# Optimization experiments

Measured on AMD Instinct MI355X. Metric: run time of the kernel, lower is better.

Reference implementation:

```python
import math
import jax
import jax.numpy as jnp
from jax import lax

D_MODEL = 2048
BATCH = 2
SEQ = 16384
DEPTH = 2

GRID_W = 64
CTX_LEN = 256
ROPE_THETA = 10000.0
Q_BLOCK = 128
NORM_EPS = 1e-6
NEG_INF = -1e30

N_BRANCHES = 4
BRANCH_WIDTH = D_MODEL // 4
MLSTM_HEADS = 4
MLSTM_DV = BRANCH_WIDTH // MLSTM_HEADS
MLSTM_DK = MLSTM_DV // 2
MLSTM_CHUNK = 128
DIFF_HEADS = 4
DIFF_D = BRANCH_WIDTH // (2 * DIFF_HEADS)
SWA_HEADS = 8
SWA_KV_HEADS = 2
SWA_D = BRANCH_WIDTH // SWA_HEADS
SWA_WINDOW = 128
GQA_HEADS = 4
GQA_KV_HEADS = 2
GQA_D = BRANCH_WIDTH // GQA_HEADS
FFN_HIDDEN = -(-8 * D_MODEL // (3 * 256)) * 256

IN_SPLITS = (
    MLSTM_HEADS * MLSTM_DK,
    MLSTM_HEADS * MLSTM_DK,
    MLSTM_HEADS * MLSTM_DV,
    MLSTM_HEADS * MLSTM_DV,
    4 * MLSTM_HEADS,
    DIFF_HEADS * 2 * DIFF_D,
    DIFF_HEADS * 2 * DIFF_D,
    DIFF_HEADS * 2 * DIFF_D,
    SWA_HEADS * SWA_D,
    SWA_KV_HEADS * SWA_D,
    SWA_KV_HEADS * SWA_D,
    GQA_HEADS * GQA_D,
    GQA_KV_HEADS * GQA_D,
    GQA_KV_HEADS * GQA_D,
    N_BRANCHES * D_MODEL,
)
D_IN = sum(IN_SPLITS)


def rms_norm(x, g):
    xf = x.astype(jnp.float32)
    y = xf * lax.rsqrt(jnp.mean(xf * xf, axis=-1, keepdims=True) + NORM_EPS)
    return (y * g.astype(jnp.float32)).astype(x.dtype)


def modulate(h, shift, scale):
    return h * (1 + scale) + shift


def split_cols(p):
    offsets = []
    acc = 0
    for s in IN_SPLITS[:-1]:
        acc += s
        offsets.append(acc)
    return jnp.split(p, offsets, axis=-1)


def axial_rope_tables(rows, head_dim):
    row = jnp.repeat(jnp.arange(rows, dtype=jnp.float32), GRID_W)
    col = jnp.tile(jnp.arange(GRID_W, dtype=jnp.float32), rows)
    n_freq = head_dim // 4
    inv = ROPE_THETA ** (-jnp.arange(n_freq, dtype=jnp.float32) / n_freq)
    ang = jnp.stack([row[:, None] * inv, col[:, None] * inv], axis=1)
    return jnp.cos(ang), jnp.sin(ang)


def apply_rope(x, cos, sin):
    b, n, h, d = x.shape
    xr = x.reshape(b, n, h, 2, 2, d // 4)
    x1, x2 = xr[..., 0, :], xr[..., 1, :]
    c = cos[None, :, None].astype(x.dtype)
    s = sin[None, :, None].astype(x.dtype)
    return jnp.stack([x1 * c - x2 * s, x2 * c + x1 * s], axis=-2).reshape(b, n, h, d)


def dense_gqa(q, k, v, sink=None):
    b, nq, hq, d = q.shape
    hkv, dv = k.shape[2], v.shape[-1]
    g = hq // hkv
    nb = nq // Q_BLOCK
    qb = q.reshape(b, nb, Q_BLOCK, hkv, g, d).transpose(1, 0, 2, 3, 4, 5)
    scale = d ** -0.5

    def block(qblk):
        s = jnp.einsum("bqhgd,bkhd->bhgqk", qblk, k).astype(jnp.float32) * scale
        if sink is not None:
            sk = jnp.broadcast_to(sink.astype(jnp.float32).reshape(1, hkv, g, 1, 1), s.shape[:-1] + (1,))
            p = jax.nn.softmax(jnp.concatenate([s, sk], axis=-1), axis=-1)[..., :-1]
        else:
            p = jax.nn.softmax(s, axis=-1)
        return jnp.einsum("bhgqk,bkhd->bqhgd", p.astype(v.dtype), v)

    o = lax.map(block, qb)
    return o.transpose(1, 0, 2, 3, 4, 5).reshape(b, nq, hq, dv)


def window_attention(q, k, v, k_ctx, v_ctx, sink):
    b, n, hq, d = q.shape
    hkv = k.shape[2]
    g = hq // hkv
    nb = n // Q_BLOCK
    nc = k_ctx.shape[1]
    span = Q_BLOCK + 2 * SWA_WINDOW
    pad = ((0, 0), (SWA_WINDOW, SWA_WINDOW), (0, 0), (0, 0))
    k_pad = jnp.pad(k, pad)
    v_pad = jnp.pad(v, pad)
    qb = q.reshape(b, nb, Q_BLOCK, hkv, g, d).transpose(1, 0, 2, 3, 4, 5)
    scale = d ** -0.5
    sink_l = sink.astype(jnp.float32).reshape(1, hkv, g, 1, 1)

    def block(args):
        j, qblk = args
        start = j * Q_BLOCK
        kb = lax.dynamic_slice_in_dim(k_pad, start, span, axis=1)
        vb = lax.dynamic_slice_in_dim(v_pad, start, span, axis=1)
        qpos = start + jnp.arange(Q_BLOCK)
        kpos = start - SWA_WINDOW + jnp.arange(span)
        valid = (jnp.abs(qpos[:, None] - kpos[None, :]) <= SWA_WINDOW) & (kpos[None, :] >= 0) & (kpos[None, :] < n)
        s_band = jnp.einsum("bqhgd,bkhd->bhgqk", qblk, kb).astype(jnp.float32) * scale
        s_band = jnp.where(valid, s_band, NEG_INF)
        s_ctx = jnp.einsum("bqhgd,bkhd->bhgqk", qblk, k_ctx).astype(jnp.float32) * scale
        s_sink = jnp.broadcast_to(sink_l, s_ctx.shape[:-1] + (1,))
        p = jax.nn.softmax(jnp.concatenate([s_ctx, s_band, s_sink], axis=-1), axis=-1).astype(v.dtype)
        return (jnp.einsum("bhgqk,bkhd->bqhgd", p[..., :nc], v_ctx)
                + jnp.einsum("bhgqk,bkhd->bqhgd", p[..., nc:nc + span], vb))

    o = lax.map(block, (jnp.arange(nb), qb))
    return o.transpose(1, 0, 2, 3, 4, 5).reshape(b, n, hq, v.shape[-1])


def diff_attention(q, k, v, lam):
    b, nq, h, _, d = q.shape
    nb = nq // Q_BLOCK
    qb = q.reshape(b, nb, Q_BLOCK, h, 2, d).transpose(1, 0, 2, 3, 4, 5)
    scale = d ** -0.5
    lam_f = lam.astype(jnp.float32)[None, :, None, None]

    def block(qblk):
        s = jnp.einsum("bqhmd,bkhmd->bhmqk", qblk, k).astype(jnp.float32) * scale
        p = jax.nn.softmax(s, axis=-1)
        a = p[:, :, 0] - lam_f * p[:, :, 1]
        return jnp.einsum("bhqk,bkhe->bqhe", a.astype(v.dtype), v)

    o = lax.map(block, qb)
    return o.transpose(1, 0, 2, 3, 4).reshape(b, nq, h, v.shape[-1])


def mlstm_chunked(q, k, v, ig, lf, state):
    b, n, h, dk = q.shape
    dv = v.shape[-1]
    L = MLSTM_CHUNK
    nc = n // L

    def to_chunks(a):
        a = a.astype(jnp.float32).reshape((b, nc, L, h) + a.shape[3:])
        return jnp.moveaxis(a, 2, 3).swapaxes(0, 1)

    xs = (to_chunks(q), to_chunks(k) * (dk ** -0.5), to_chunks(v), to_chunks(ig), to_chunks(lf))
    tril = jnp.tril(jnp.ones((L, L), dtype=bool))

    def step(carry, inp):
        C, nv, m = carry
        qc, kc, vc, ic, fc = inp
        bcum = jnp.cumsum(fc, axis=-1)
        dmat = bcum[..., :, None] - bcum[..., None, :] + ic[..., None, :]
        dmat = jnp.where(tril, dmat, NEG_INF)
        inter = bcum + m[..., None]
        m_t = jnp.maximum(inter, jnp.max(dmat, axis=-1))
        w_intra = jnp.exp(dmat - m_t[..., None])
        w_inter = jnp.exp(inter - m_t)
        s = jnp.einsum("bhtd,bhsd->bhts", qc, kc) * w_intra
        num = (w_inter[..., None] * jnp.einsum("bhvd,bhtd->bhtv", C, qc)
               + jnp.einsum("bhts,bhsv->bhtv", s, vc))
        den = w_inter * jnp.einsum("bhd,bhtd->bht", nv, qc) + jnp.sum(s, axis=-1)
        hout = num / jnp.maximum(jnp.abs(den), jnp.exp(-m_t))[..., None]
        b_last = bcum[..., -1]
        log_w = b_last[..., None] - bcum + ic
        m_new = jnp.maximum(b_last + m, jnp.max(log_w, axis=-1))
        decay = jnp.exp(b_last + m - m_new)
        w_s = jnp.exp(log_w - m_new[..., None])
        C_new = decay[..., None, None] * C + jnp.einsum("bhs,bhsv,bhsd->bhvd", w_s, vc, kc)
        n_new = decay[..., None] * nv + jnp.einsum("bhs,bhsd->bhd", w_s, kc)
        return (C_new, n_new, m_new), hout

    state, hs = lax.scan(step, state, xs)
    hs = jnp.moveaxis(hs.swapaxes(0, 1), 2, 3).reshape(b, n, h, dv)
    return hs.astype(v.dtype), state


def mlstm_mixer(pc, pl, gate_b, norm_g, ctx_out):
    def prep(p):
        q, k, v, o, gt = p
        b, n = q.shape[:2]
        q = q.reshape(b, n, MLSTM_HEADS, MLSTM_DK)
        k = k.reshape(b, n, MLSTM_HEADS, MLSTM_DK)
        v = v.reshape(b, n, MLSTM_HEADS, MLSTM_DV)
        gt = gt.astype(jnp.float32).reshape(b, n, 4, MLSTM_HEADS) + gate_b.astype(jnp.float32)
        fwd = (q, k, v, gt[:, :, 0], jax.nn.log_sigmoid(gt[:, :, 1]))
        bwd = tuple(jnp.flip(a, axis=1) for a in (q, k, v, gt[:, :, 2], jax.nn.log_sigmoid(gt[:, :, 3])))
        return fwd, bwd, o

    fc, bc, oc = prep(pc)
    fl, bl, ol = prep(pl)
    b = ol.shape[0]
    zero = (jnp.zeros((b, MLSTM_HEADS, MLSTM_DV, MLSTM_DK), jnp.float32),
            jnp.zeros((b, MLSTM_HEADS, MLSTM_DK), jnp.float32),
            jnp.zeros((b, MLSTM_HEADS), jnp.float32))
    hc_f, st_f = mlstm_chunked(*fc, zero)
    hl_f, _ = mlstm_chunked(*fl, st_f)
    hc_b, st_b = mlstm_chunked(*bc, zero)
    hl_b, _ = mlstm_chunked(*bl, st_b)
    g = norm_g.reshape(MLSTM_HEADS, MLSTM_DV)

    def finish(h, o):
        bb, n = h.shape[:2]
        h = rms_norm(h, g).reshape(bb, n, MLSTM_HEADS * MLSTM_DV)
        return h * jax.nn.sigmoid(o)

    yl = finish(hl_f + jnp.flip(hl_b, axis=1), ol)
    yc = finish(hc_f + jnp.flip(hc_b, axis=1), oc) if ctx_out else None
    return yc, yl


def diff_mixer(pc, pl, lam_params, norm_g, lam_init, rope, ctx_out):
    def heads(p):
        q, k, v = p
        b, n = q.shape[:2]
        return (q.reshape(b, n, 2 * DIFF_HEADS, DIFF_D),
                k.reshape(b, n, 2 * DIFF_HEADS, DIFF_D),
                v.reshape(b, n, DIFF_HEADS, 2 * DIFF_D))

    qc, kc, vc = heads(pc)
    ql, kl, vl = heads(pl)
    ql = apply_rope(ql, *rope)
    kl = apply_rope(kl, *rope)

    def pair(a):
        return a.reshape(a.shape[0], a.shape[1], DIFF_HEADS, 2, DIFF_D)

    lp = lam_params.astype(jnp.float32)
    lam = jnp.exp(jnp.sum(lp[0] * lp[1], axis=-1)) - jnp.exp(jnp.sum(lp[2] * lp[3], axis=-1)) + lam_init
    g = norm_g.reshape(DIFF_HEADS, 2 * DIFF_D)

    def finish(o):
        b, n = o.shape[:2]
        return (rms_norm(o, g) * (1.0 - lam_init)).reshape(b, n, DIFF_HEADS * 2 * DIFF_D)

    k_all = jnp.concatenate([pair(kc), pair(kl)], axis=1)
    v_all = jnp.concatenate([vc, vl], axis=1)
    yl = finish(diff_attention(pair(ql), k_all, v_all, lam))
    yc = finish(diff_attention(pair(qc), pair(kc), vc, lam)) if ctx_out else None
    return yc, yl


def swa_mixer(pc, pl, sink, rope, ctx_out):
    def heads(p):
        q, k, v = p
        b, n = q.shape[:2]
        return (q.reshape(b, n, SWA_HEADS, SWA_D),
                k.reshape(b, n, SWA_KV_HEADS, SWA_D),
                v.reshape(b, n, SWA_KV_HEADS, SWA_D))

    qc, kc, vc = heads(pc)
    ql, kl, vl = heads(pl)
# ... rest of the reference not shown
```

## Files before the change

### kernel.hip

```cpp
#include <hip/hip_runtime.h>
#include <hip/hip_bf16.h>
#include <hip/hip_cooperative_groups.h>
#include <cstdio>
#include <cstdint>
namespace cg = cooperative_groups;

constexpr int DM = 2048, NBATCH = 2, SEQ = 16384, CTX = 256, DEPTH = 2;
constexpr int TPB = SEQ + CTX;
constexpr int MROWS = NBATCH * TPB;
constexpr int DIN = 13072, NMIX = 4880, PP = 5120;
constexpr int FF = 5632;
constexpr int C_MQ = 0, C_MK = 256, C_MV = 512, C_MO = 1024, C_MG = 1536, C_DQ = 1552, C_DK = 2064, C_DV = 2576, C_SQ = 3088, C_SK = 3600, C_SV = 3728,
              C_GQ = 3856, C_GK = 4368, C_GV = 4624;
constexpr int NCHUNK = TPB / 128;
constexpr float NORM_EPS = 1e-6f;

constexpr size_t MiB = 1u << 20;
constexpr size_t WS_MODP = 0;
constexpr size_t WS_MOD = 5 * MiB;
constexpr size_t WS_ROPE = 5 * MiB + 512 * 1024;
constexpr size_t WS_LAM = 5 * MiB + 768 * 1024;
constexpr size_t WS_MSC = 6 * MiB;
constexpr size_t WS_NST = 6 * MiB + 512 * 1024;
constexpr size_t WS_W = 8 * MiB;
// ... 413 lines not shown
  }
  SBAR(); qkt<DQK>(pB0, pB1, (bf16*)((char*)K_lds + SHM_K), qr, r32, hi, kcol0);
  finishSM(pA0, pA1, alA, l_reg, pa0, pa1, pa2, pa3); SBAR();
  pv_d0(o, vb0, pa0, pa1, pa2, pa3); partialSM<DQK>(pB0, pB1, m_reg, mnB, alB);
  __syncthreads(); RESC(alB);
  finishSM(pB0, pB1, alB, l_reg, pa0, pa1, pa2, pa3); SBAR();
  pv_d0(o, vb0 + (int)SHM_V, pa0, pa1, pa2, pa3);
  if (hi == 0) li_l[r32] = l_reg; asm volatile("s_waitcnt lgkmcnt(0)" ::: "memory");
  float rli[16];
#pragma unroll
  for (int r = 0; r < 16; ++r) rli[r] = __builtin_amdgcn_rcpf(li_l[crow(r, hi)]);
  bf16* Ow = Ob + (long)(wid * QBLK) * LDO;
#pragma unroll
  for (int r = 0; r < 16; ++r) { int orow = crow(r, hi);
    for (int d0 = 0; d0 < 4; ++d0) Ow[(long)orow * LDO + d0 * 32 + r32] = __float2bfloat16(o[d0][r] * rli[r]); }
#undef SLOAD
#undef SWRITE
#undef SWAIT
#undef RESC
}

__device__ __forceinline__ void swa_unit(const bf16* __restrict__ P, bf16* __restrict__ Y, int bb, int kvh, int qblk, bool isctx, const float* __restrict__ sinkl, char* lds) {
  constexpr float SCALE = 0.125f;
  int tid = threadIdx.x; asm volatile("" : "+v"(tid)); const int wid = tid >> 6, lane = tid & 63, r32 = lane & 31, hi = lane >> 5;
  const int head = kvh * 4 + (wid & 3), half = wid >> 2;
  bf16* V_lds = (bf16*)lds; bf16* K_lds = (bf16*)(lds + 2 * SHM_V);
  float* ws = (float*)(lds + 2 * SHM_V + 2 * SHM_K) + wid * 64; float* li_l = ws; float* al_l = ws + 32;
  const long rowq0 = (long)bb * TPB + (isctx ? 0 : CTX) + qblk * 64 + half * 32;
  const bf16* Qw = P + (rowq0 + r32) * PP + C_SQ + head * 64 + hi * 8;
  bf16x8 qr[4];
#pragma unroll
  for (int d0 = 0; d0 < 4; ++d0) qr[d0] = *reinterpret_cast<const bf16x8*>(Qw + d0 * 16);
  float m_reg = sinkl[head] * (1.f / SCALE), l_reg = 1.f; f32x16 o[2] = {};
  const int sr = tid >> 3, sc = (tid & 7) * 8, vst = v_st(sr, sc);
  const int vb0 = (int)(uintptr_t)V_lds + v_rd_base(lane);
  const int qpos = qblk * 64 + half * 32 + r32;
  const int ntile = isctx ? 4 : 9;
  for (int t = 0; t < ntile; ++t) {
    long krow; int kpos0 = 0; const bool band = (t >= 4);
    if (!band) krow = (long)bb * TPB + t * 64;
    else { kpos0 = qblk * 64 - 128 + (t - 4) * 64; if (kpos0 < 0 || kpos0 >= SEQ) continue; krow = (long)bb * TPB + CTX + kpos0; }
    __syncthreads();
    { const bf16x8 kv = *reinterpret_cast<const bf16x8*>(P + (krow + sr) * PP + C_SK + kvh * 64 + sc);
      const bf16x8 vv = *reinterpret_cast<const bf16x8*>(P + (krow + sr) * PP + C_SV + kvh * 64 + sc);
      *(bf16x8*)((char*)K_lds + KSWZ(sr, sc * 2)) = kv; *(bf16x8*)((char*)V_lds + vst) = vv; }
    __syncthreads();
    f32x16 p0, p1; float mn, alpha; bf16x8 pa0, pa1, pa2, pa3;
    qkt<64>(p0, p1, K_lds, qr, r32, hi, 0);
    if (band) {
#pragma unroll
      for (int r = 0; r < 16; ++r) { const int d0_ = qpos - (kpos0 + crow(r, hi)); if (d0_ > 128 || d0_ < -128) p0[r] = -1e30f; const int d1_ = d0_ - 32; if (d1_ > 128 || d1_ < -128) p1[r] = -1e30f; }
    }
    partialSM<64>(p0, p1, m_reg, mn, alpha);
    if (__any(alpha < 1.f)) { if (hi == 0) al_l[r32] = alpha; asm volatile("s_waitcnt lgkmcnt(0)" ::: "memory");
#pragma unroll
      for (int d = 0; d < 2; ++d)
#pragma unroll
        for (int r = 0; r < 16; ++r) o[d][r] *= al_l[crow(r, hi)]; }
    finishSM(p0, p1, alpha, l_reg, pa0, pa1, pa2, pa3); SBAR();
    pv_one<0>(o[0], vb0, pa0, pa1, pa2, pa3); pv_one<1>(o[1], vb0, pa0, pa1, pa2, pa3);
  }
  if (hi == 0) li_l[r32] = l_reg; asm volatile("s_waitcnt lgkmcnt(0)" ::: "memory");
  float rli[16];
#pragma unroll
  for (int r = 0; r < 16; ++r) rli[r] = __builtin_amdgcn_rcpf(li_l[crow(r, hi)]);
  bf16* Ow = Y + rowq0 * DM + 1024 + head * 64;
#pragma unroll
  for (int r = 0; r < 16; ++r) { const int orow = crow(r, hi);
#pragma unroll
    for (int d0 = 0; d0 < 2; ++d0) Ow[(long)orow * DM + d0 * 32 + r32] = __float2bfloat16(o[d0][r] * rli[r]); }
  __syncthreads();
}
#undef KSWZ
#undef SBAR
}

#define LAS __attribute__((address_space(3)))
#ifndef PH_MASK
#define PH_MASK 0xFFFFF
#endif
#ifndef MX_MASK
#define MX_MASK 15
#endif
typedef __hip_bfloat16 hbf16;
struct Args { const float* in[21]; float* out; unsigned char* ws; int pad0, pad1; };
struct Frame { int tid, lane, wave, G, vcu, gw, NGW; unsigned char* ws; char* lds; };

__device__ __forceinline__ Frame make_frame(unsigned char* ws, char* lds) {
    Frame F; int t = threadIdx.x; asm volatile("" : "+v"(t)); F.tid = t; F.lane = t & 63; F.wave = __builtin_amdgcn_readfirstlane(t >> 6); F.G = gridDim.x;
    { const int bx = blockIdx.x; F.vcu = (F.G % 8 == 0) ? (bx % 8) * (F.G / 8) + bx / 8 : bx; }
    F.gw = F.vcu * 8 + F.wave; F.NGW = F.G * 8; F.ws = ws; F.lds = lds; return F;
}
typedef const __attribute__((address_space(4))) Args* CArgsP0;
__device__ __forceinline__ void s0_phase(const Frame& F, CArgsP0 a) {
    float* sv = (float*)F.lds;
    float* modp = (float*)(F.ws + WS_MODP);
    const float* c = a->in[1]; const float* cctx = a->in[3]; const float* adaw = a->in[4];
    for (int it = blockIdx.x; it < 793; it += F.G) {
        if (it < 768) {
            const int l = it / 384, r = it % 384, ks = r / 24, ch = r % 24;
            __syncthreads();
            if (F.tid < 384) { const int w = F.tid >> 7, dd = F.tid & 127, d = ks * 128 + dd; const float cv = (w < 2) ? c[w * DM + d] : cctx[d]; sv[F.tid] = cv / (1.f + expf(-cv)); }
            __syncthreads();
            const int j = ch * 512 + F.tid;
            const float* W = adaw + (size_t)l * DM * 12288 + (size_t)(ks * 128) * 12288 + j;
            float a0 = 0.f, a1 = 0.f, a2 = 0.f;
#pragma unroll 8
            for (int dd = 0; dd < 128; ++dd) { const float wv = W[(size_t)dd * 12288]; a0 += sv[dd] * wv; a1 += sv[128 + dd] * wv; a2 += sv[256 + dd] * wv; }
            float* o = modp + (size_t)((l * 16 + ks) * 3) * 12288 + j;
            o[0] = a0; o[12288] = a1; o[2 * 12288] = a2;
        } else if (it < 792) {
            const int idx = (it - 768) * 512 + F.tid;
            float* tab = (float*)(F.ws + WS_ROPE);
            int pos, f, nf; float* cdst; float* sdst;
            if (idx < 4096) { pos = idx >> 4; f = idx & 15; nf = 16; cdst = tab + idx; sdst = tab + 4096 + idx; }
            else { const int i2 = idx - 4096; pos = i2 >> 5; f = i2 & 31; nf = 32; cdst = tab + 8192 + i2; sdst = tab + 16384 + i2; }
            const float inv = exp2f(-(float)f / (float)nf * 13.287712379549449f);
            const float ang = (float)pos * inv;
            double rev = (double)ang * 0.15915494309189535; rev -= floor(rev);
            const float fr = (float)rev;
            *cdst = __builtin_amdgcn_cosf(fr); *sdst = __builtin_amdgcn_sinf(fr);
        } else {
            const int l = F.wave >> 2, h = F.wave & 3; const float* lp = a->in[10] + (size_t)l * 4 * 4 * 64;
            float pa = lp[(0 * 4 + h) * 64 + F.lane] * lp[(1 * 4 + h) * 64 + F.lane], pb = lp[(2 * 4 + h) * 64 + F.lane] * lp[(3 * 4 + h) * 64 + F.lane];
            pa = wave_sum(pa); pb = wave_sum(pb);
            const float lam_init = (l == 0) ? 0.2f : 0.35550906759f;
            if (F.lane == 0) ((float*)(F.ws + WS_LAM))[l * 4 + h] = expf(pa) - expf(pb) + lam_init;
        }
    }
}

__device__ __forceinline__ int map_win(int j) { return j < NMIX ? j : -1; }
__device__ __forceinline__ int map_gate(int R) { const int pn = R >> 8, c = R & 255; const int i = 2 * (c >> 7) + ((c & 31) >> 4), oc = 64 * pn + 16 * ((c & 127) >> 5) + (c & 15); return NMIX + i * DM + oc; }
__device__ __forceinline__ int map_up(int R) { const int pn = R >> 8, c = R & 255; return (c >> 7) * FF + 128 * pn + (c & 127); }
template <int MAP> __device__ __forceinline__ void transpose_item(const float* __restrict__ W, int Nsrc, int K, bf16raw* __restrict__ WT, int kb, int nb, float* scr, int lane) {
    const int k0 = 64 * kb, n0 = 32 * nb; const int jr = n0 + (lane & 31);
    const int col = (MAP == 0) ? jr : (MAP == 1) ? map_win(jr) : (MAP == 2) ? map_gate(jr) : map_up(jr);
#pragma unroll 8
    for (int i = 0; i < 32; ++i) { const int kk = 2 * i + (lane >> 5); scr[kk * 33 + (lane & 31)] = (col >= 0) ? W[(size_t)(k0 + kk) * Nsrc + col] : 0.f; }
    asm volatile("s_waitcnt lgkmcnt(0)" ::: "memory");
    const int cch = lane & 7;
#pragma unroll
    for (int j = 0; j < 4; ++j) { const int n = (lane >> 3) + 8 * j; const float* s = scr + (8 * cch) * 33 + n;
        u32x4_t o; o.x = pk2(s[0 * 33], s[1 * 33]); o.y = pk2(s[2 * 33], s[3 * 33]); o.z = pk2(s[4 * 33], s[5 * 33]); o.w = pk2(s[6 * 33], s[7 * 33]);
        *(u32x4_t*)(WT + (size_t)(n0 + n) * K + k0 + 8 * cch) = o; }
    asm volatile("s_waitcnt lgkmcnt(0)" ::: "memory");
}
__device__ __forceinline__ void s1_phase(const Frame& F, CArgsP0 a, int l) {
    if (l == 0) {
        const float* modp = (const float*)(F.ws + WS_MODP); float* mod = (float*)(F.ws + WS_MOD); const float* adab = a->in[5];
        for (int idx = blockIdx.x * 512 + F.tid; idx < 2 * 3 * 12288; idx += F.G * 512) {
            const int l2 = idx / (3 * 12288), rem = idx - l2 * 3 * 12288, w = rem / 12288, j = rem - w * 12288;
            float s = adab[l2 * 12288 + j];
#pragma unroll
            for (int ks = 0; ks < 16; ++ks) s += modp[(size_t)((l2 * 16 + ks) * 3 + w) * 12288 + j];
            mod[idx] = s;
        }
    }
    float* scr = (float*)F.lds + F.wave * (64 * 33);
    const float* w_in = a->in[7] + (size_t)l * DM * DIN; const float* w_br = a->in[15] + (size_t)l * 4 * 512 * DM; const float* w_out = a->in[16] + (size_t)l * DM * DM;
    const float* w_up = a->in[18] + (size_t)l * DM * 2 * FF; const float* w_dn = a->in[19] + (size_t)l * FF * DM;
    constexpr int I_IN = 32 * (PP / 32), I_G = 32 * (8192 / 32), I_B = 4 * 8 * 64, I_O = 32 * 64, I_U = 32 * (2 * FF / 32), I_D = (FF / 64) * 64;
    constexpr int NITEMS = I_IN + I_G + I_B + I_O + I_U + I_D;
    for (int it = F.gw; it < NITEMS; it += F.NGW) {
        int r = it;
        if (r < I_IN) { const int nblk = PP / 32; transpose_item<1>(w_in, DIN, DM, (bf16raw*)(F.ws + WS_WIN), r / nblk, r % nblk, scr, F.lane); continue; } r -= I_IN;
        if (r < I_G) { const int nblk = 8192 / 32; transpose_item<2>(w_in, DIN, DM, (bf16raw*)(F.ws + WS_WG), r / nblk, r % nblk, scr, F.lane); continue; } r -= I_G;
        if (r < I_B) { const int i = r / 512, rr = r % 512; transpose_item<0>(w_br + (size_t)i * 512 * DM, DM, 512, (bf16raw*)(F.ws + WS_WB) + (size_t)i * DM * 512, rr / 64, rr % 64, scr, F.lane); continue; } r -= I_B;
        if (r < I_O) { transpose_item<0>(w_out, DM, DM, (bf16raw*)(F.ws + WS_WOUT), r / 64, r % 64, scr, F.lane); continue; } r -= I_O;
        if (r < I_U) { const int nblk = 2 * FF / 32; transpose_item<3>(w_up, 2 * FF, DM, (bf16raw*)(F.ws + WS_WUP), r / nblk, r % nblk, scr, F.lane); continue; } r -= I_U;
// ... 216 lines not shown
        for (int a = 0; a < 4; ++a) { rs[a] = 0.f;
#pragma unroll
            for (int e = 0; e < 8; ++e) num[a][e] = 0.f; }
        {
            const int wv16 = 16 * F.wave;
            const int sbeg = dir ? wv16 : 0, send = dir ? 128 : wv16 + 16;
#pragma unroll 1
            for (int s0 = sbeg; s0 < send; s0 += 4) {
                f32x4_t S4[4];
#pragma unroll
                for (int a = 0; a < 4; ++a) S4[a] = *(const f32x4_t*)(Ss + (4 * tg + a) * SP + s0);
#pragma unroll
                for (int ss = 0; ss < 4; ++ss) { float vf[8]; unpack8(*(const u32x4_t*)(vs + (s0 + ss) * 128 + 8 * vg), vf);
#pragma unroll
                    for (int a = 0; a < 4; ++a) { const float sv = S4[a][ss]; rs[a] += sv;
#pragma unroll
                        for (int e = 0; e < 8; ++e) num[a][e] += sv * vf[e]; } }
            }
        }
        __syncthreads();
        {
            float qc[4][8], nq[4];
#pragma unroll
            for (int a = 0; a < 4; ++a) { nq[a] = 0.f;
#pragma unroll
                for (int e = 0; e < 8; ++e) qc[a][e] = 0.f; }
#pragma unroll 1
            for (int d0 = 0; d0 < 64; d0 += 8) {
                float qf[4][8];
#pragma unroll
                for (int a = 0; a < 4; ++a) { unpack8(*(const u32x4_t*)(qs + (4 * tg + a) * 64 + d0), qf[a]);
#pragma unroll
                    for (int e = 0; e < 8; ++e) nq[a] += nst[d0 + e] * qf[a][e]; }
#pragma unroll
                for (int e = 0; e < 8; ++e) { float cf[8]; unpack8(*(const u32x4_t*)(kc + (8 * vg + e) * KP + d0), cf);
#pragma unroll
                    for (int a = 0; a < 4; ++a)
#pragma unroll
                        for (int k = 0; k < 8; ++k) qc[a][e] += cf[k] * qf[a][k]; }
            }
#pragma unroll
            for (int a = 0; a < 4; ++a) { const int t = 4 * tg + a; const float Mt = M_tok[t], winter = expf(m_prev - Mt);
                const float den = winter * nq[a] + rs[a]; const float dn = fmaxf(fabsf(den), expf(-(bc_tok[t] + Mt))); const float inv = 1.0f / dn;
#pragma unroll
                for (int e = 0; e < 8; ++e) hsum[a][e] += (winter * qc[a][e] + num[a][e]) * inv; }
        }
    }
    float gmm[8];
#pragma unroll
    for (int e = 0; e < 8; ++e) gmm[e] = ng[head * 128 + 8 * vg + e];
#pragma unroll
    for (int a = 0; a < 4; ++a) { float ss = 0.f;
#pragma unroll
        for (int e = 0; e < 8; ++e) ss += hsum[a][e] * hsum[a][e];
        ss += __shfl_xor(ss, 1); ss += __shfl_xor(ss, 2); ss += __shfl_xor(ss, 4); ss += __shfl_xor(ss, 8);
        const float rstd = 1.0f / sqrtf(ss * (1.f / 128.f) + NORM_EPS);
        const int row = r0 + 4 * tg + a; float of[8]; unpack8(*(const u32x4_t*)(P + (size_t)row * PP + C_MO + head * 128 + 8 * vg), of);
        float yv[8];
#pragma unroll
        for (int e = 0; e < 8; ++e) yv[e] = hsum[a][e] * rstd * gmm[e] * sigmoid_f(of[e]);
        *(u32x4_t*)(Y + (size_t)row * DM + head * 128 + 8 * vg) = pack8(yv); }
    (void)misc;
}

__device__ __forceinline__ void diff_post_phase(const Frame& F, const bf16raw* __restrict__ T, const float* __restrict__ lam, const float* __restrict__ g, float one_minus, bf16raw* __restrict__ Y) {
    const int h = F.lane >> 4, c8 = (F.lane & 15) * 8; const float lm = lam[h]; float gm[8];
#pragma unroll
    for (int e = 0; e < 8; ++e) gm[e] = g[h * 128 + c8 + e] * one_minus;
    for (int r = F.gw; r < MROWS; r += F.NGW) {
        float o1[8], o2[8]; unpack8(*(const u32x4_t*)(T + (size_t)r * 1024 + (2 * h) * 128 + c8), o1); unpack8(*(const u32x4_t*)(T + (size_t)r * 1024 + (2 * h + 1) * 128 + c8), o2);
        float ss = 0.f;
#pragma unroll
        for (int e = 0; e < 8; ++e) { o1[e] -= lm * o2[e]; ss += o1[e] * o1[e]; }
        ss += __shfl_xor(ss, 1); ss += __shfl_xor(ss, 2); ss += __shfl_xor(ss, 4); ss += __shfl_xor(ss, 8);
        const float rstd = 1.0f / sqrtf(ss * (1.f / 128.f) + NORM_EPS);
#pragma unroll
        for (int e = 0; e < 8; ++e) o1[e] *= rstd * gm[e];
        *(u32x4_t*)(Y + (size_t)r * DM + 512 + h * 128 + c8) = pack8(o1);
    }
}

__device__ __forceinline__ void mixer_phase(const Frame& F, CArgsP0 a, int l) {
    const hbf16* P = (const hbf16*)(F.ws + WS_P); hbf16* Yb = (hbf16*)(F.ws + WS_Y); hbf16* DT = (hbf16*)(F.ws + WS_DTMP);
    if (MX_MASK & 1) for (int k = F.vcu; k < 1536; k += F.G) {
        const int i = k >> 8, rem = k & 255, xcd = rem >> 5, idx = rem & 31;
        __syncthreads();
        if (i < 4) { const int id = xcd * 4 + i, combo = id >> 1, qb = (id & 1) * 32 + idx, bb = combo >> 3, sh = combo & 7, h = sh >> 1, m = sh & 1;
            const long rq = (long)bb * TPB + CTX + qb * 256, rk = (long)bb * TPB;
            att::attn_dense_body<64, 1024>(P + rq * PP + C_DQ + h * 128 + m * 64, P + rk * PP + C_DK + h * 128, P + rk * PP + C_DV + h * 128, DT + rq * 1024 + sh * 128, TPB, m * 64, F.lds);
        } else { const int id = xcd * 2 + (i - 4), combo = id >> 1, qb = (id & 1) * 32 + idx, bb = combo >> 2, h = combo & 3;
            const long rq = (long)bb * TPB + CTX + qb * 256, rk = (long)bb * TPB;
            att::attn_dense_body<128, DM>(P + rq * PP + C_GQ + h * 128, P + rk * PP + C_GK + (h >> 1) * 128, P + rk * PP + C_GV + (h >> 1) * 128, Yb + rq * DM + 1536 + h * 128, TPB, 0, F.lds);
        }
    }
    if (MX_MASK & 1) for (int k = F.vcu; k < 24; k += F.G) {
        __syncthreads();
        if (k < 16) { const int bb = k >> 3, sh = k & 7, h = sh >> 1, m = sh & 1; const long rq = (long)bb * TPB;
            att::attn_dense_body<64, 1024>(P + rq * PP + C_DQ + h * 128 + m * 64, P + rq * PP + C_DK + h * 128, P + rq * PP + C_DV + h * 128, DT + rq * 1024 + sh * 128, CTX, m * 64, F.lds);
        } else { const int k2 = k - 16, bb = k2 >> 2, h = k2 & 3; const long rq = (long)bb * TPB;
            att::attn_dense_body<128, DM>(P + rq * PP + C_GQ + h * 128, P + rq * PP + C_GK + (h >> 1) * 128, P + rq * PP + C_GV + (h >> 1) * 128, Yb + rq * DM + 1536 + h * 128, CTX, 0, F.lds);
        }
    }
    __syncthreads();
    const float* sinkl = a->in[12] + l * 8;
    if (MX_MASK & 2) for (int k = F.vcu; k < 1040; k += F.G) {
        if (k < 1024) att::swa_unit(P, Yb, k >> 9, (k >> 8) & 1, k & 255, false, sinkl, F.lds);
        else { const int k2 = k - 1024; att::swa_unit(P, Yb, k2 >> 3, (k2 >> 2) & 1, k2 & 3, true, sinkl, F.lds); }
    }
    const float* gb = a->in[8] + l * 16; const float* ng = a->in[9] + l * 512;
    if (MX_MASK & 4) for (int k = F.vcu; k < 8 * NCHUNK; k += F.G) { const int bb = k / (4 * NCHUNK), rem = k - bb * 4 * NCHUNK, head = rem / NCHUNK, tb = rem - head * NCHUNK;
        mlstm_c_unit(F, (const bf16raw*)P, gb, ng, (bf16raw*)Yb, bb, head, tb); }
    __syncthreads();
}

typedef const __attribute__((address_space(4))) Args* CArgsP;
__device__ __forceinline__ CArgsP get_args() { CArgsP p = (CArgsP)__builtin_amdgcn_kernarg_segment_ptr(); asm volatile("" : "+s"(p)); return p; }
#define PHASE_BEGIN CArgsP ap = get_args(); unsigned char* ws = ap->ws; const Frame F = make_frame(ws, (char*)lds); (void)F;
__global__ void __launch_bounds__(512, 2) fwd_megakernel(Args a_unused) {
    extern __shared__ __attribute__((aligned(16))) unsigned char lds[];
    cg::grid_group grid = cg::this_grid();
    PG8_LAS unsigned char* glds = (PG8_LAS unsigned char*)lds;
    if (PH_MASK & 1) { PHASE_BEGIN s0_phase(F, ap); }
    grid.sync();
#pragma unroll 1
    for (int l = 0; l < DEPTH; ++l) {
        if (PH_MASK & 2) { PHASE_BEGIN s1_phase(F, ap, l); }
        grid.sync();
        if (PH_MASK & 4) { PHASE_BEGIN const float* modl = (const float*)(ws + WS_MOD) + (size_t)l * 3 * 12288;
            const XPtr xin = (l == 0) ? XPtr{ap->in[0], ap->in[2]} : XPtr{ap->out, (const float*)(ws + WS_XC)};
            norm_mod_phase(F, xin, ap->in[6] + l * DM, modl, 0, 1, (bf16raw*)(ws + WS_H)); }
        grid.sync();
        if (PH_MASK & 8) { PHASE_BEGIN
            pg8::Gemm g{(const pg8::bf16_t*)(ws + WS_H), (const pg8::bf16_t*)(ws + WS_WIN), MROWS, PP, DM, DM, 0, 0}; pg8::StaticOrder S; S.init(MROWS, PP, F.G, (int)blockIdx.x);
            pg8::EpiBf16<0> E{(pg8::bf16_t*)(ws + WS_P), PP, nullptr, 0, 0, 1.f};
            pg8::gemm_phase<pg8::EpiBf16<0>, pg8::StaticOrder, true, true>(glds, g, S, E);
        }
        grid.sync();
        if (PH_MASK & 16) { PHASE_BEGIN rope_phase(F, (bf16raw*)(ws + WS_P), ap->in[13] + l * 128, ap->in[14] + l * 128); }
        if (PH_MASK & 32) { PHASE_BEGIN mlstm_a_phase(F, (const bf16raw*)(ws + WS_P), ap->in[8] + l * 16); }
        grid.sync();
        if (PH_MASK & 64) { PHASE_BEGIN mlstm_b_phase(F); }
        grid.sync();
        if (PH_MASK & 128) { PHASE_BEGIN mixer_phase(F, ap, l); }
        grid.sync();
        if (PH_MASK & 256) { PHASE_BEGIN diff_post_phase(F, (const bf16raw*)(ws + WS_DTMP), (const float*)(ws + WS_LAM) + l * 4, ap->in[11] + l * 512, (l == 0) ? 0.8f : 0.64449093241f, (bf16raw*)(ws + WS_Y)); }
        grid.sync();
        if (PH_MASK & 512) { PHASE_BEGIN
            pg8::Gemm g{(const pg8::bf16_t*)(ws + WS_Y), (const pg8::bf16_t*)(ws + WS_WB), MROWS, 8192, 512, DM, 8, 512}; pg8::StaticOrder S; S.init(MROWS, 8192, F.G, (int)blockIdx.x);
            pg8::EpiBf16<0> E{(pg8::bf16_t*)(ws + WS_BIG), DM, nullptr, DM, (size_t)MROWS * DM, 1.f};
            pg8::gemm_phase<pg8::EpiBf16<0>, pg8::StaticOrder, true, true>(glds, g, S, E);
        }
        grid.sync();
        if (PH_MASK & 1024) { PHASE_BEGIN
            pg8::Gemm g{(const pg8::bf16_t*)(ws + WS_H), (const pg8::bf16_t*)(ws + WS_WG), MROWS, 8192, DM, DM, 0, 0}; pg8::StaticOrder S; S.init(MROWS, 8192, F.G, (int)blockIdx.x);
            pg8::EpiGate E{(const pg8::bf16_t*)(ws + WS_BIG), (pg8::bf16_t*)(ws + WS_Y), (size_t)MROWS * DM};
            pg8::gemm_phase<pg8::EpiGate, pg8::StaticOrder, true, true>(glds, g, S, E);
        }
        grid.sync();
        if (PH_MASK & 2048) { PHASE_BEGIN
            const float* modl = (const float*)(ws + WS_MOD) + (size_t)l * 3 * 12288; float* xc = (float*)(ws + WS_XC);
            pg8::Gemm g{(const pg8::bf16_t*)(ws + WS_Y), (const pg8::bf16_t*)(ws + WS_WOUT), MROWS, DM, DM, DM, 0, 0}; pg8::StaticOrder S; S.init(MROWS, DM, F.G, (int)blockIdx.x);
            pg8::EpiResid E{(l == 0) ? ap->in[0] : (const float*)ap->out, (l == 0) ? ap->in[2] : (const float*)xc, ap->out, xc, modl, 2};
            pg8::gemm_phase<pg8::EpiResid, pg8::StaticOrder, true, true>(glds, g, S, E);
        }
        grid.sync();
        if (PH_MASK & 4) { PHASE_BEGIN const float* modl = (const float*)(ws + WS_MOD) + (size_t)l * 3 * 12288;
            norm_mod_phase(F, XPtr{ap->out, (const float*)(ws + WS_XC)}, ap->in[17] + l * DM, modl, 3, 4, (bf16raw*)(ws + WS_H)); }
        grid.sync();
        if (PH_MASK & 4096) { PHASE_BEGIN
            pg8::Gemm g{(const pg8::bf16_t*)(ws + WS_H), (const pg8::bf16_t*)(ws + WS_WUP), MROWS, 2 * FF, DM, DM, 0, 0}; pg8::StaticOrder S; S.init(MROWS, 2 * FF, F.G, (int)blockIdx.x);
            pg8::EpiSwiGLU E{(pg8::bf16_t*)(ws + WS_BIG), FF};
            pg8::gemm_phase<pg8::EpiSwiGLU, pg8::StaticOrder, true, true>(glds, g, S, E);
        }
        grid.sync();
        if (PH_MASK & 8192) { PHASE_BEGIN
            const float* modl = (const float*)(ws + WS_MOD) + (size_t)l * 3 * 12288; float* xc = (float*)(ws + WS_XC);
            pg8::Gemm g{(const pg8::bf16_t*)(ws + WS_BIG), (const pg8::bf16_t*)(ws + WS_WDN), MROWS, DM, FF, FF, 0, 0}; pg8::StaticOrder S; S.init(MROWS, DM, F.G, (int)blockIdx.x);
            pg8::EpiResid E{ap->out, xc, ap->out, xc, modl, 5};
            pg8::gemm_phase<pg8::EpiResid, pg8::StaticOrder, true, true>(glds, g, S, E);
        }
        grid.sync();
    }
    if (PH_MASK & 16384) { PHASE_BEGIN final_norm_phase(F, ap->out, ap->in[20]); }
}

extern "C" void kernel_launch(void* const* d_in, const int* in_sizes, int n_in, void* d_out, int out_size, void* d_ws, size_t ws_size, hipStream_t stream) {
    static int grid = 0;
    if (grid == 0) {
        if (n_in != 21 || out_size != NBATCH * SEQ * DM || ws_size < WS_END) { fprintf(stderr, "kernel_launch: unexpected shapes: n_in %d out %d ws %zu (need %zu)\n", n_in, out_size, ws_size, (size_t)WS_END); grid = -1; return; }
        int dev = 0, cus = 0, per_cu = 0;
        if (hipGetDevice(&dev) != hipSuccess || hipDeviceGetAttribute(&cus, hipDeviceAttributeMultiprocessorCount, dev) != hipSuccess) { grid = -1; return; }
        if (hipFuncSetAttribute((const void*)fwd_megakernel, hipFuncAttributeMaxDynamicSharedMemorySize, LDS_BYTES) != hipSuccess) { fprintf(stderr, "kernel_launch: hipFuncSetAttribute failed\n"); grid = -1; return; }
        if (hipOccupancyMaxActiveBlocksPerMultiprocessor(&per_cu, (const void*)fwd_megakernel, 512, LDS_BYTES) != hipSuccess || per_cu < 1) per_cu = 1;
        (void)hipGetLastError();
        grid = cus;
        fprintf(stderr, "kernel_launch: cus %d per_cu %d grid %d ws %zu\n", cus, per_cu, grid, ws_size);
    }
    if (grid < 0) return;
    Args a{};
    for (int i = 0; i < 21; ++i) a.in[i] = (const float*)d_in[i];
    a.out = (float*)d_out; a.ws = (unsigned char*)d_ws;
    void* args[] = {&a};
    const hipError_t e = hipLaunchCooperativeKernel((const void*)fwd_megakernel, dim3(grid), dim3(512), args, LDS_BYTES, stream);
    if (e != hipSuccess) fprintf(stderr, "kernel_launch: cooperative launch failed: %s (grid %d)\n", hipGetErrorString(e), grid);
}
```

Before: 17.35 ms.

## Replace grid.sync with hierarchical XCD barrier and skip context rows in last layer

Swaps the cooperative-groups grid barrier for a custom two-level barrier: each block first arrives at a per-XCD counter, then one representative per XCD meets at a top-level counter, with spin timeouts. It also adds a RowOrder scheduler that, in the last layer, runs the post-mixer GEMMs only on latent rows and skips the context rows, which are never read afterwards. The barrier scheme risks correctness through the memory-ordering fences and adds a memset launch on every call. The REP/REPX debug repetition macros default to off.

```diff
diff --git a/kernel.hip b/kernel.hip
--- a/kernel.hip
+++ b/kernel.hip
@@ -519,10 +519,88 @@
 #ifndef MX_MASK
 #define MX_MASK 15
 #endif
+#ifndef DBL_MASK
+#define DBL_MASK 0
+#endif
+#ifndef DBL_MX
+#define DBL_MX 0
+#endif
+#define REP(bit) for (int rep_ = 0; rep_ < ((DBL_MASK & (bit)) ? 2 : 1); ++rep_)
+#define REPX(bit) for (int rep_ = 0; rep_ < ((DBL_MX & (bit)) ? 2 : 1); ++rep_)
 typedef __hip_bfloat16 hbf16;
 struct Args { const float* in[21]; float* out; unsigned char* ws; int pad0, pad1; };
 struct Frame { int tid, lane, wave, G, vcu, gw, NGW; unsigned char* ws; char* lds; };
 
+#define XB_TMO      128
+#define XB_XCNT(j)  (256  + 64 * (j))
+#define XB_XSUB(j)  (1280 + 64 * (j))
+#define XB_XGEN(j)  (2304 + 64 * (j))
+#define XB_TOP      3328
+#define XB_TOPGEN   3392
+#define XCD_BAR_WORDS 3456
+#define XB_SPIN_CAP (1u << 18)
+
+__device__ __forceinline__ unsigned xb_ld(unsigned* p)              { return __hip_atomic_load(p, __ATOMIC_RELAXED, __HIP_MEMORY_SCOPE_AGENT); }
+__device__ __forceinline__ unsigned xb_add(unsigned* p, unsigned v) { return __hip_atomic_fetch_add(p, v, __ATOMIC_RELAXED, __HIP_MEMORY_SCOPE_AGENT); }
+__device__ __forceinline__ unsigned xb_xcc_id() { return (unsigned)__builtin_amdgcn_s_getreg((3 << 11) | 20) & 0xFu; }
+#define XB_SPIN(cond, bar) do { unsigned _sp = 0; while (cond) { __builtin_amdgcn_s_sleep(1); \
+    if ((++_sp & 255u) == 0u) { if (xb_ld(&(bar)[XB_TMO])) break; if (_sp > XB_SPIN_CAP) { atomicAdd(&(bar)[XB_TMO], 1u); break; } } } } while (0)
+
+struct XcdBarrier {
+    unsigned* bar; unsigned x;
+    volatile LAS unsigned* st;
+};
+
+__device__ __forceinline__ XcdBarrier xcd_barrier_post(unsigned* bar, volatile LAS unsigned* st) {
+    XcdBarrier b; b.bar = bar; b.x = xb_xcc_id(); b.st = st;
+    if (threadIdx.x == 0) (void)xb_add(&bar[XB_XCNT(b.x)], 1u);
+    return b;
+}
+__device__ __forceinline__ void xcd_barrier_complete(unsigned* bar, unsigned x, unsigned& nloc, unsigned& nx) {
+    const unsigned G = gridDim.x * gridDim.y * gridDim.z;
+    unsigned sum, cnt, mine, sp = 0u;
+    for (;;) {
+        sum = 0u; cnt = 0u; mine = 0u;
+#pragma unroll
+        for (unsigned j = 0; j < 16; ++j) { const unsigned c = xb_ld(&bar[XB_XCNT(j)]); sum += c; cnt += (c > 0u) ? 1u : 0u; mine = (j == x) ? c : mine; }
+        if (sum == G) break;
+        __builtin_amdgcn_s_sleep(1);
+        if ((++sp & 255u) == 0u) { if (xb_ld(&bar[XB_TMO])) break; if (sp > XB_SPIN_CAP) { atomicAdd(&bar[XB_TMO], 1u); break; } }
+    }
+    nloc = mine > 0u ? mine : 1u; nx = cnt > 0u ? cnt : 1u;
+}
+
+__device__ __forceinline__ void xcd_barrier(const XcdBarrier& b) {
+    asm volatile("s_waitcnt vmcnt(0)" ::: "memory");
+    __syncthreads();
+    if (threadIdx.x == 0) {
+        unsigned* bar = b.bar;
+        __builtin_amdgcn_s_waitcnt(0);
+        unsigned nloc = b.st[0], nx = b.st[1];
+        if (nloc == 0u) { xcd_barrier_complete(bar, b.x, nloc, nx); b.st[0] = nloc; b.st[1] = nx; }
+        const unsigned old = xb_add(&bar[XB_XSUB(b.x)], 1u);
+        const unsigned gen = old / nloc;
+        if (old + 1u == (gen + 1u) * nloc) {
+            __builtin_amdgcn_fence(__ATOMIC_RELEASE, "agent");
+            asm volatile("s_waitcnt vmcnt(0)" ::: "memory");
+            const unsigned og = xb_add(&bar[XB_TOP], 1u);
+            const unsigned tg = og / nx;
+            if (og + 1u == (tg + 1u) * nx) xb_add(&bar[XB_TOPGEN], 1u);
+            else XB_SPIN(xb_ld(&bar[XB_TOPGEN]) == tg, bar);
+            __builtin_amdgcn_fence(__ATOMIC_ACQUIRE, "agent");
+            xb_add(&bar[XB_XGEN(b.x)], 1u);
+            asm volatile("s_waitcnt vmcnt(0)" ::: "memory");
+        } else {
+            XB_SPIN(xb_ld(&bar[XB_XGEN(b.x)]) == gen, bar);
+            __builtin_amdgcn_fence(__ATOMIC_ACQUIRE, "agent");
+            asm volatile("s_waitcnt vmcnt(0)" ::: "memory");
+        }
+    }
+    __syncthreads();
+}
+
+constexpr size_t WS_BAR = 7 * MiB + 512 * 1024;
+constexpr int LDS_BARST = LDS_BYTES - 64;
 __device__ __forceinline__ Frame make_frame(unsigned char* ws, char* lds) {
     Frame F; int t = threadIdx.x; asm volatile("" : "+v"(t)); F.tid = t; F.lane = t & 63; F.wave = __builtin_amdgcn_readfirstlane(t >> 6); F.G = gridDim.x;
     { const int bx = blockIdx.x; F.vcu = (F.G % 8 == 0) ? (bx % 8) * (F.G / 8) + bx / 8 : bx; }
@@ -905,7 +983,7 @@
 
 __device__ __forceinline__ void mixer_phase(const Frame& F, CArgsP0 a, int l) {
     const hbf16* P = (const hbf16*)(F.ws + WS_P); hbf16* Yb = (hbf16*)(F.ws + WS_Y); hbf16* DT = (hbf16*)(F.ws + WS_DTMP);
-    if (MX_MASK & 1) for (int k = F.vcu; k < 1536; k += F.G) {
+    REPX(1) if (MX_MASK & 1) for (int k = F.vcu; k < 1536; k += F.G) {
         const int i = k >> 8, rem = k & 255, xcd = rem >> 5, idx = rem & 31;
         __syncthreads();
         if (i < 4) { const int id = xcd * 4 + i, combo = id >> 1, qb = (id & 1) * 32 + idx, bb = combo >> 3, sh = combo & 7, h = sh >> 1, m = sh & 1;
@@ -926,16 +1004,22 @@
     }
     __syncthreads();
     const float* sinkl = a->in[12] + l * 8;
-    if (MX_MASK & 2) for (int k = F.vcu; k < 1040; k += F.G) {
+    REPX(2) if (MX_MASK & 2) for (int k = F.vcu; k < 1040; k += F.G) {
         if (k < 1024) att::swa_unit(P, Yb, k >> 9, (k >> 8) & 1, k & 255, false, sinkl, F.lds);
         else { const int k2 = k - 1024; att::swa_unit(P, Yb, k2 >> 3, (k2 >> 2) & 1, k2 & 3, true, sinkl, F.lds); }
     }
     const float* gb = a->in[8] + l * 16; const float* ng = a->in[9] + l * 512;
-    if (MX_MASK & 4) for (int k = F.vcu; k < 8 * NCHUNK; k += F.G) { const int bb = k / (4 * NCHUNK), rem = k - bb * 4 * NCHUNK, head = rem / NCHUNK, tb = rem - head * NCHUNK;
+    REPX(4) if (MX_MASK & 4) for (int k = F.vcu; k < 8 * NCHUNK; k += F.G) { const int bb = k / (4 * NCHUNK), rem = k - bb * 4 * NCHUNK, head = rem / NCHUNK, tb = rem - head * NCHUNK;
         mlstm_c_unit(F, (const bf16raw*)P, gb, ng, (bf16raw*)Yb, bb, head, tb); }
     __syncthreads();
 }
 
+struct RowOrder { pg8::StaticOrder S; int skip;
+    __device__ void init(int N, int G, int c, int skip_) { skip = skip_; S.init(skip_ ? NBATCH * SEQ : MROWS, N, G, c); }
+    __device__ bool next(int i, pg8::Unit& u) const { if (!S.next(i, u)) return false; if (skip) u.pm += 1 + (u.pm >= 64 ? 1 : 0); return true; }
+    __device__ __forceinline__ void a_ready(const pg8::Unit&) const {}
+    __device__ __forceinline__ void done(const pg8::Unit&) const {}
+};
 typedef const __attribute__((address_space(4))) Args* CArgsP;
 __device__ __forceinline__ CArgsP get_args() { CArgsP p = (CArgsP)__builtin_amdgcn_kernarg_segment_ptr(); asm volatile("" : "+s"(p)); return p; }
 #define PHASE_BEGIN CArgsP ap = get_args(); unsigned char* ws = ap->ws; const Frame F = make_frame(ws, (char*)lds); (void)F;
@@ -943,66 +1027,70 @@
     extern __shared__ __attribute__((aligned(16))) unsigned char lds[];
     cg::grid_group grid = cg::this_grid();
     PG8_LAS unsigned char* glds = (PG8_LAS unsigned char*)lds;
-    if (PH_MASK & 1) { PHASE_BEGIN s0_phase(F, ap); }
+    if (threadIdx.x < 16) ((LAS unsigned*)((LAS unsigned char*)lds + LDS_BARST))[threadIdx.x] = 0u;
+    __syncthreads();
+    { CArgsP ap0 = get_args(); (void)xcd_barrier_post((unsigned*)(ap0->ws + WS_BAR), (volatile LAS unsigned*)((LAS unsigned char*)lds + LDS_BARST)); }
+#define GBAR() do { CArgsP apb = get_args(); XcdBarrier xb_; xb_.bar = (unsigned*)(apb->ws + WS_BAR); xb_.x = xb_xcc_id(); xb_.st = (volatile LAS unsigned*)((LAS unsigned char*)lds + LDS_BARST); xcd_barrier(xb_); } while (0)
+    REP(1) if (PH_MASK & 1) { PHASE_BEGIN s0_phase(F, ap); }
     grid.sync();
 #pragma unroll 1
     for (int l = 0; l < DEPTH; ++l) {
-        if (PH_MASK & 2) { PHASE_BEGIN s1_phase(F, ap, l); }
-        grid.sync();
-        if (PH_MASK & 4) { PHASE_BEGIN const float* modl = (const float*)(ws + WS_MOD) + (size_t)l * 3 * 12288;
+        REP(2) if (PH_MASK & 2) { PHASE_BEGIN s1_phase(F, ap, l); }
+        GBAR();
+        REP(4) if (PH_MASK & 4) { PHASE_BEGIN const float* modl = (const float*)(ws + WS_MOD) + (size_t)l * 3 * 12288;
             const XPtr xin = (l == 0) ? XPtr{ap->in[0], ap->in[2]} : XPtr{ap->out, (const float*)(ws + WS_XC)};
             norm_mod_phase(F, xin, ap->in[6] + l * DM, modl, 0, 1, (bf16raw*)(ws + WS_H)); }
-        grid.sync();
-        if (PH_MASK & 8) { PHASE_BEGIN
+        GBAR();
+        REP(8) if (PH_MASK & 8) { PHASE_BEGIN
             pg8::Gemm g{(const pg8::bf16_t*)(ws + WS_H), (const pg8::bf16_t*)(ws + WS_WIN), MROWS, PP, DM, DM, 0, 0}; pg8::StaticOrder S; S.init(MROWS, PP, F.G, (int)blockIdx.x);
             pg8::EpiBf16<0> E{(pg8::bf16_t*)(ws + WS_P), PP, nullptr, 0, 0, 1.f};
             pg8::gemm_phase<pg8::EpiBf16<0>, pg8::StaticOrder, true, true>(glds, g, S, E);
         }
-        grid.sync();
+        GBAR();
         if (PH_MASK & 16) { PHASE_BEGIN rope_phase(F, (bf16raw*)(ws + WS_P), ap->in[13] + l * 128, ap->in[14] + l * 128); }
-        if (PH_MASK & 32) { PHASE_BEGIN mlstm_a_phase(F, (const bf16raw*)(ws + WS_P), ap->in[8] + l * 16); }
-        grid.sync();
+        REP(32) if (PH_MASK & 32) { PHASE_BEGIN mlstm_a_phase(F, (const bf16raw*)(ws + WS_P), ap->in[8] + l * 16); }
+        GBAR();
         if (PH_MASK & 64) { PHASE_BEGIN mlstm_b_phase(F); }
-        grid.sync();
+        GBAR();
         if (PH_MASK & 128) { PHASE_BEGIN mixer_phase(F, ap, l); }
-        grid.sync();
-        if (PH_MASK & 256) { PHASE_BEGIN diff_post_phase(F, (const bf16raw*)(ws + WS_DTMP), (const float*)(ws + WS_LAM) + l * 4, ap->in[11] + l * 512, (l == 0) ? 0.8f : 0.64449093241f, (bf16raw*)(ws + WS_Y)); }
-        grid.sync();
-        if (PH_MASK & 512) { PHASE_BEGIN
-            pg8::Gemm g{(const pg8::bf16_t*)(ws + WS_Y), (const pg8::bf16_t*)(ws + WS_WB), MROWS, 8192, 512, DM, 8, 512}; pg8::StaticOrder S; S.init(MROWS, 8192, F.G, (int)blockIdx.x);
+        GBAR();
+        REP(256) if (PH_MASK & 256) { PHASE_BEGIN diff_post_phase(F, (const bf16raw*)(ws + WS_DTMP), (const float*)(ws + WS_LAM) + l * 4, ap->in[11] + l * 512, (l == 0) ? 0.8f : 0.64449093241f, (bf16raw*)(ws + WS_Y)); }
+        GBAR();
+        REP(512) if (PH_MASK & 512) { PHASE_BEGIN
+            pg8::Gemm g{(const pg8::bf16_t*)(ws + WS_Y), (const pg8::bf16_t*)(ws + WS_WB), MROWS, 8192, 512, DM, 8, 512}; RowOrder S; S.init(8192, F.G, (int)blockIdx.x, l == DEPTH - 1);
             pg8::EpiBf16<0> E{(pg8::bf16_t*)(ws + WS_BIG), DM, nullptr, DM, (size_t)MROWS * DM, 1.f};
-            pg8::gemm_phase<pg8::EpiBf16<0>, pg8::StaticOrder, true, true>(glds, g, S, E);
-        }
-        grid.sync();
-        if (PH_MASK & 1024) { PHASE_BEGIN
-            pg8::Gemm g{(const pg8::bf16_t*)(ws + WS_H), (const pg8::bf16_t*)(ws + WS_WG), MROWS, 8192, DM, DM, 0, 0}; pg8::StaticOrder S; S.init(MROWS, 8192, F.G, (int)blockIdx.x);
+            pg8::gemm_phase<pg8::EpiBf16<0>, RowOrder, true, true>(glds, g, S, E);
+        }
+        GBAR();
+        REP(1024) if (PH_MASK & 1024) { PHASE_BEGIN
+            pg8::Gemm g{(const pg8::bf16_t*)(ws + WS_H), (const pg8::bf16_t*)(ws + WS_WG), MROWS, 8192, DM, DM, 0, 0}; RowOrder S; S.init(8192, F.G, (int)blockIdx.x, l == DEPTH - 1);
             pg8::EpiGate E{(const pg8::bf16_t*)(ws + WS_BIG), (pg8::bf16_t*)(ws + WS_Y), (size_t)MROWS * DM};
-            pg8::gemm_phase<pg8::EpiGate, pg8::StaticOrder, true, true>(glds, g, S, E);
-        }
-        grid.sync();
+            pg8::gemm_phase<pg8::EpiGate, RowOrder, true, true>(glds, g, S, E);
+        }
+        GBAR();
         if (PH_MASK & 2048) { PHASE_BEGIN
             const float* modl = (const float*)(ws + WS_MOD) + (size_t)l * 3 * 12288; float* xc = (float*)(ws + WS_XC);
-            pg8::Gemm g{(const pg8::bf16_t*)(ws + WS_Y), (const pg8::bf16_t*)(ws + WS_WOUT), MROWS, DM, DM, DM, 0, 0}; pg8::StaticOrder S; S.init(MROWS, DM, F.G, (int)blockIdx.x);
+            pg8::Gemm g{(const pg8::bf16_t*)(ws + WS_Y), (const pg8::bf16_t*)(ws + WS_WOUT), MROWS, DM, DM, DM, 0, 0}; RowOrder S; S.init(DM, F.G, (int)blockIdx.x, l == DEPTH - 1);
             pg8::EpiResid E{(l == 0) ? ap->in[0] : (const float*)ap->out, (l == 0) ? ap->in[2] : (const float*)xc, ap->out, xc, modl, 2};
-            pg8::gemm_phase<pg8::EpiResid, pg8::StaticOrder, true, true>(glds, g, S, E);
-        }
-        grid.sync();
-        if (PH_MASK & 4) { PHASE_BEGIN const float* modl = (const float*)(ws + WS_MOD) + (size_t)l * 3 * 12288;
+            pg8::gemm_phase<pg8::EpiResid, RowOrder, true, true>(glds, g, S, E);
+        }
+        GBAR();
+        REP(4) if (PH_MASK & 4) { PHASE_BEGIN const float* modl = (const float*)(ws + WS_MOD) + (size_t)l * 3 * 12288;
             norm_mod_phase(F, XPtr{ap->out, (const float*)(ws + WS_XC)}, ap->in[17] + l * DM, modl, 3, 4, (bf16raw*)(ws + WS_H)); }
-        grid.sync();
-        if (PH_MASK & 4096) { PHASE_BEGIN
-            pg8::Gemm g{(const pg8::bf16_t*)(ws + WS_H), (const pg8::bf16_t*)(ws + WS_WUP), MROWS, 2 * FF, DM, DM, 0, 0}; pg8::StaticOrder S; S.init(MROWS, 2 * FF, F.G, (int)blockIdx.x);
+        GBAR();
+        REP(4096) if (PH_MASK & 4096) { PHASE_BEGIN
+            pg8::Gemm g{(const pg8::bf16_t*)(ws + WS_H), (const pg8::bf16_t*)(ws + WS_WUP), MROWS, 2 * FF, DM, DM, 0, 0}; RowOrder S; S.init(2 * FF, F.G, (int)blockIdx.x, l == DEPTH - 1);
             pg8::EpiSwiGLU E{(pg8::bf16_t*)(ws + WS_BIG), FF};
-            pg8::gemm_phase<pg8::EpiSwiGLU, pg8::StaticOrder, true, true>(glds, g, S, E);
-        }
-        grid.sync();
+            pg8::gemm_phase<pg8::EpiSwiGLU, RowOrder, true, true>(glds, g, S, E);
+        }
+        GBAR();
         if (PH_MASK & 8192) { PHASE_BEGIN
             const float* modl = (const float*)(ws + WS_MOD) + (size_t)l * 3 * 12288; float* xc = (float*)(ws + WS_XC);
-            pg8::Gemm g{(const pg8::bf16_t*)(ws + WS_BIG), (const pg8::bf16_t*)(ws + WS_WDN), MROWS, DM, FF, FF, 0, 0}; pg8::StaticOrder S; S.init(MROWS, DM, F.G, (int)blockIdx.x);
+            pg8::Gemm g{(const pg8::bf16_t*)(ws + WS_BIG), (const pg8::bf16_t*)(ws + WS_WDN), MROWS, DM, FF, FF, 0, 0}; RowOrder S; S.init(DM, F.G, (int)blockIdx.x, l == DEPTH - 1);
             pg8::EpiResid E{ap->out, xc, ap->out, xc, modl, 5};
-            pg8::gemm_phase<pg8::EpiResid, pg8::StaticOrder, true, true>(glds, g, S, E);
-        }
-        grid.sync();
+            pg8::gemm_phase<pg8::EpiResid, RowOrder, true, true>(glds, g, S, E);
+        }
+        GBAR();
     }
     if (PH_MASK & 16384) { PHASE_BEGIN final_norm_phase(F, ap->out, ap->in[20]); }
 }
@@ -1023,6 +1111,7 @@
     Args a{};
     for (int i = 0; i < 21; ++i) a.in[i] = (const float*)d_in[i];
     a.out = (float*)d_out; a.ws = (unsigned char*)d_ws;
+    (void)hipMemsetAsync((char*)d_ws + WS_BAR, 0, XCD_BAR_WORDS * 4, stream);
     void* args[] = {&a};
     const hipError_t e = hipLaunchCooperativeKernel((const void*)fwd_megakernel, dim3(grid), dim3(512), args, LDS_BYTES, stream);
     if (e != hipSuccess) fprintf(stderr, "kernel_launch: cooperative launch failed: %s (grid %d)\n", hipGetErrorString(e), grid);
```

Measured after the change: 16.82 ms. -3.1%, faster.
